# Optimization experiments

Hardware: AMD Instinct MI355X
Metric: run time of the kernel (lower is better)

The kernel has to match this reference:

```python
import jax, jax.numpy as jnp
from jax import lax
import numpy as np

D_MODEL = 1024
BATCH = 8
SEQ = 4096
DEPTH = 2

HEAD_DIM = 64
ROPE_THETA = 500000.0
PARTIAL_ROT = HEAD_DIM // 4
NORM_EPS = 1e-6
Q_BLOCK = 128

NSA_HEADS = 8
NSA_GROUPS = 2
NSA_REP = NSA_HEADS // NSA_GROUPS
CMP_LEN = 32
CMP_STRIDE = 16
CMP_HID = 4 * HEAD_DIM
SLC_LEN = 64
SLC_TOPK = 16
WIN = 512
NSA_Q_BLOCK = 32

FOX_HEADS = 8

MLA_HEADS = 8
MLA_Q_LORA = 384
MLA_KV_LORA = 256
MLA_NOPE = 64
MLA_ROPE = 32
MLA_V = 64

D_FF = 2816
CONV_W = 3

NSA_W = NSA_HEADS * HEAD_DIM
NSA_KV_W = NSA_GROUPS * HEAD_DIM
FOX_W = FOX_HEADS * HEAD_DIM
MLA_W = MLA_HEADS * MLA_V

IN_SIZES = (
    NSA_W,
    6 * NSA_KV_W,
    3 * NSA_HEADS,
    3 * FOX_W,
    FOX_HEADS,
    MLA_Q_LORA,
    MLA_KV_LORA,
    MLA_ROPE,
    3 * D_MODEL,
)
N_IN = NSA_W + 6 * NSA_KV_W + 3 * NSA_HEADS + 3 * FOX_W + FOX_HEADS + MLA_Q_LORA + MLA_KV_LORA + MLA_ROPE + 3 * D_MODEL


def rms_norm(x, g):
    xf = x.astype(jnp.float32)
    y = xf * lax.rsqrt(jnp.mean(xf * xf, axis=-1, keepdims=True) + NORM_EPS)
    return (y * g.astype(jnp.float32)).astype(x.dtype)


def rotary(x, positions, rot_dim):
    half = rot_dim // 2
    inv_freq = ROPE_THETA ** (-jnp.arange(half, dtype=jnp.float32) / half)
    ang = positions.astype(jnp.float32)[..., None] * inv_freq
    ang = ang.reshape(ang.shape[:2] + (1,) * (x.ndim - 3) + (half,))
    cos, sin = jnp.cos(ang), jnp.sin(ang)
    xr = x[..., :rot_dim].astype(jnp.float32)
    x1, x2 = xr[..., :half], xr[..., half:]
    rot = jnp.concatenate([x1 * cos - x2 * sin, x2 * cos + x1 * sin], axis=-1).astype(x.dtype)
    return jnp.concatenate([rot, x[..., rot_dim:]], axis=-1)


def masked_softmax(s, mask):
    s = jnp.where(mask, s.astype(jnp.float32), -jnp.inf)
    m = jnp.max(s, axis=-1, keepdims=True)
    m = jnp.where(jnp.isfinite(m), m, 0.0)
    p = jnp.exp(s - m)
    return p / jnp.maximum(jnp.sum(p, axis=-1, keepdims=True), 1e-30)


def causal_attention_blocked(q, k, v, scale, log_decay=None):
    B, S, H, _ = q.shape
    dv = v.shape[-1]
    k_pos = jnp.arange(S)
    F = None if log_decay is None else jnp.transpose(log_decay, (0, 2, 1))

    def block(i):
        t0 = i * Q_BLOCK
        qb = lax.dynamic_slice_in_dim(q, t0, Q_BLOCK, axis=1)
        s = jnp.einsum('bqhd,bshd->bhqs', qb, k).astype(jnp.float32) * scale
        if F is not None:
            fq = lax.dynamic_slice_in_dim(F, t0, Q_BLOCK, axis=2)
            s = s + fq[..., None] - F[:, :, None, :]
        q_pos = t0 + jnp.arange(Q_BLOCK)
        p = masked_softmax(s, k_pos[None, :] <= q_pos[:, None])
        return jnp.einsum('bhqs,bshd->bqhd', p.astype(v.dtype), v)

    out = lax.map(block, jnp.arange(S // Q_BLOCK))
    return jnp.moveaxis(out, 0, 1).reshape(B, S, H, dv)


def nsa_mixer(q, kv, gate_logits, positions, pe_k, w1_k, w2_k, pe_v, w1_v, w2_v):
    B, S, _ = q.shape
    G, R, Dh = NSA_GROUPS, NSA_REP, HEAD_DIM
    scale = Dh ** -0.5
    q = q.reshape(B, S, G, R, Dh)
    k_cmp, v_cmp, k_slc, v_slc, k_win, v_win = [t.reshape(B, S, G, Dh) for t in jnp.split(kv, 6, axis=-1)]

    n_cmp = (S - CMP_LEN) // CMP_STRIDE + 1
    blk_idx = CMP_STRIDE * np.arange(n_cmp)[:, None] + np.arange(CMP_LEN)[None, :]

    def compress(t, pe, w1, w2):
        blocks = t[:, blk_idx] + pe[:, None, :]
        blocks = jnp.transpose(blocks, (0, 1, 3, 2, 4)).reshape(B, n_cmp, G, CMP_LEN * Dh)
        return jax.nn.gelu(blocks @ w1) @ w2

    kc = compress(k_cmp, pe_k, w1_k, w2_k)
    vc = compress(v_cmp, pe_v, w1_v, w2_v)
    t_np = np.arange(S)
    cmp_end = CMP_STRIDE * np.arange(n_cmp) + CMP_LEN - 1
    s_cmp = jnp.einsum('bsgrd,bngd->bgrsn', q, kc).astype(jnp.float32) * scale
    p_cmp = masked_softmax(s_cmp, cmp_end[None, :] <= t_np[:, None])
    o_cmp = jnp.einsum('bgrsn,bngd->bsgrd', p_cmp.astype(vc.dtype), vc)

    n_slc = S // SLC_LEN
    c0 = CMP_STRIDE * np.arange(n_cmp)[:, None]
    s0 = SLC_LEN * np.arange(n_slc)[None, :]
    overlap = np.clip(np.minimum(c0 + CMP_LEN, s0 + SLC_LEN) - np.maximum(c0, s0), 0, None) / CMP_LEN
    imp = jnp.einsum('bgrsn,nj->bgsj', p_cmp, jnp.asarray(overlap, jnp.float32))
    cur = t_np // SLC_LEN
    j = np.arange(n_slc)
    forced = (j[None, :] == 0) | (j[None, :] == cur[:, None]) | (j[None, :] == cur[:, None] - 1)
    future = j[None, :] > cur[:, None]
    imp = jnp.where(forced, 1e9, jnp.where(future, -1e9, imp))
    n_top = min(SLC_TOPK, n_slc)
    _, sel = lax.top_k(imp, n_top)

    q_r = rotary(q, positions, PARTIAL_ROT)
    k_slc = rotary(k_slc, positions, PARTIAL_ROT)
    k_win = rotary(k_win, positions, PARTIAL_ROT)
    k_slc_b = jnp.transpose(k_slc.reshape(B, n_slc, SLC_LEN, G, Dh), (0, 3, 1, 2, 4))
    v_slc_b = jnp.transpose(v_slc.reshape(B, n_slc, SLC_LEN, G, Dh), (0, 3, 1, 2, 4))
    pad = ((0, 0), (WIN, 0), (0, 0), (0, 0))
    k_win_p = jnp.pad(k_win, pad)
    v_win_p = jnp.pad(v_win, pad)
    b_ix = jnp.arange(B)[:, None, None, None]
    g_ix = jnp.arange(G)[None, :, None, None]
    QB = NSA_Q_BLOCK

    def block(i):
        t0 = i * QB
        qb = lax.dynamic_slice_in_dim(q_r, t0, QB, axis=1)
        tq = t0 + jnp.arange(QB)
        idx = lax.dynamic_slice_in_dim(sel, t0, QB, axis=2)
        kg = k_slc_b[b_ix, g_ix, idx]
        vg = v_slc_b[b_ix, g_ix, idx]
        s = jnp.einsum('bqgrd,bgqnld->bgrqnl', qb, kg).astype(jnp.float32) * scale
        s_pos = idx[..., None] * SLC_LEN + jnp.arange(SLC_LEN)
        m_sel = (s_pos <= tq[None, None, :, None, None]).reshape(B, G, 1, QB, n_top * SLC_LEN)
        p = masked_softmax(s.reshape(B, G, R, QB, n_top * SLC_LEN), m_sel)
        o_s = jnp.einsum('bgrqk,bgqkd->bqgrd', p.astype(vg.dtype), vg.reshape(B, G, QB, n_top * SLC_LEN, Dh))
        kw = lax.dynamic_slice_in_dim(k_win_p, t0, QB + WIN, axis=1)
        vw = lax.dynamic_slice_in_dim(v_win_p, t0, QB + WIN, axis=1)
        s_w = jnp.einsum('bqgrd,bkgd->bgrqk', qb, kw).astype(jnp.float32) * scale
        kpos = t0 - WIN + jnp.arange(QB + WIN)
        diff = tq[:, None] - kpos[None, :]
        m_win = (kpos[None, :] >= 0) & (diff >= 0) & (diff < WIN)
        p_w = masked_softmax(s_w, m_win)
        o_w = jnp.einsum('bgrqk,bkgd->bqgrd', p_w.astype(vw.dtype), vw)
        return o_s, o_w

    o_slc, o_win = lax.map(block, jnp.arange(S // QB))
    o_slc = jnp.moveaxis(o_slc, 0, 1).reshape(B, S, G, R, Dh)
    o_win = jnp.moveaxis(o_win, 0, 1).reshape(B, S, G, R, Dh)
    g = jax.nn.sigmoid(gate_logits.astype(jnp.float32)).astype(q.dtype).reshape(B, S, G, R, 3)
    o = g[..., 0:1] * o_cmp + g[..., 1:2] * o_slc + g[..., 2:3] * o_win
    return o.reshape(B, S, NSA_W)


def fox_mixer(qkv, f_logits, b_forget):
    B, S, _ = qkv.shape
    q, k, v = [t.reshape(B, S, FOX_HEADS, HEAD_DIM) for t in jnp.split(qkv, 3, axis=-1)]
    log_f = jax.nn.log_sigmoid(f_logits.astype(jnp.float32) + b_forget.astype(jnp.float32))
    F = jnp.cumsum(log_f, axis=1)
    o = causal_attention_blocked(q, k, v, HEAD_DIM ** -0.5, F)
    return o.reshape(B, S, FOX_W)


def mla_mixer(c_q, c_kv, k_rope, positions, q_norm, w_uq, kv_norm, w_ukv):
    B, S, _ = c_q.shape
    H = MLA_HEADS
    q = (rms_norm(c_q, q_norm) @ w_uq).reshape(B, S, H, MLA_NOPE + MLA_ROPE)
    kv = (rms_norm(c_kv, kv_norm) @ w_ukv).reshape(B, S, H, MLA_NOPE + MLA_V)
    q_nope, q_pe = q[..., :MLA_NOPE], rotary(q[..., MLA_NOPE:], positions, MLA_ROPE)
    k_nope, v = kv[..., :MLA_NOPE], kv[..., MLA_NOPE:]
    k_pe = rotary(k_rope, positions, MLA_ROPE)
    qf = jnp.concatenate([q_nope, q_pe], axis=-1)
    kf = jnp.concatenate([k_nope, jnp.broadcast_to(k_pe[:, :, None, :], (B, S, H, MLA_ROPE))], axis=-1)
    o = causal_attention_blocked(qf, kf, v, (MLA_NOPE + MLA_ROPE) ** -0.5)
    return o.reshape(B, S, MLA_W)


def hybrid_mixer(x, positions, norm, w_in, b_forget, pe_k, w1_k, w2_k, pe_v, w1_v, w2_v,
                 q_norm, w_uq, kv_norm, w_ukv, w_br_nsa, w_br_fox, w_br_mla, w_out):
    B, S, D = x.shape
    h = rms_norm(x, norm)
    proj = h @ w_in
    (nsa_q, nsa_kv, nsa_g, fox_qkv, fox_f, mla_cq, mla_ckv, mla_kr, merge_g) = jnp.split(
        proj, np.cumsum(IN_SIZES)[:-1].tolist(), axis=-1)
    o_nsa = nsa_mixer(nsa_q, nsa_kv, nsa_g, positions, pe_k, w1_k, w2_k, pe_v, w1_v, w2_v)
    o_fox = fox_mixer(fox_qkv, fox_f, b_forget)
    o_mla = mla_mixer(mla_cq, mla_ckv, mla_kr, positions, q_norm, w_uq, kv_norm, w_ukv)
    gates = jax.nn.sigmoid(merge_g.astype(jnp.float32)).astype(x.dtype).reshape(B, S, 3, D)
    merged = (gates[:, :, 0] * (o_nsa @ w_br_nsa)
              + gates[:, :, 1] * (o_fox @ w_br_fox)
              + gates[:, :, 2] * (o_mla @ w_br_mla))
    return merged @ w_out


def conv_ffn(x, norm, w_up, conv_w, conv_b, w_down):
    S = x.shape[1]
    h = rms_norm(x, norm)
    u, v = jnp.split(h @ w_up, 2, axis=-1)
    up = jnp.pad(u, ((0, 0), (CONV_W - 1, 0), (0, 0)))
    uc = sum(conv_w[k] * up[:, k:k + S] for k in range(CONV_W)) + conv_b
    return (jax.nn.silu(uc) * v) @ w_down


def setup_inputs(seed: int = 0) -> dict:
    key = jax.random.key(seed)
    ks = jax.random.split(key, 32)
    f32 = jnp.float32
    L = DEPTH

    def nrm(i, shape, scale):
        return jax.random.normal(ks[i], shape, f32) * scale

    x = nrm(0, (BATCH, SEQ, D_MODEL), 1.0)
    positions = (jax.random.randint(ks[1], (BATCH, 1), 0, 1024, dtype=jnp.int32)
                 + jnp.arange(SEQ, dtype=jnp.int32)[None, :])
    return {
        "x": x,
        "positions": positions,
        "mix_norm": 1.0 + nrm(2, (L, D_MODEL), 0.02),
        "w_in": nrm(3, (L, D_MODEL, N_IN), D_MODEL ** -0.5),
        "b_forget": jax.random.uniform(ks[4], (L, FOX_HEADS), f32, 2.0, 6.0),
        "cmp_pe_k": nrm(5, (L, CMP_LEN, HEAD_DIM), 0.1),
# ... rest of the reference not shown
```

## Files before the change

### kernel.hip

```cpp
#include <hip/hip_runtime.h>
#include <hip/hip_cooperative_groups.h>
#include <stdint.h>
#include <stdio.h>
#include <type_traits>
namespace cg = cooperative_groups;

#ifndef ONE_LAUNCH
#define ONE_LAUNCH 1

#endif

#define DI __device__ __forceinline__
typedef unsigned short bf16_t;
typedef short bf16x8 __attribute__((ext_vector_type(8)));
typedef float f32x4 __attribute__((ext_vector_type(4)));
typedef float f32x16 __attribute__((ext_vector_type(16)));
typedef float f32x2 __attribute__((ext_vector_type(2)));
typedef __bf16 bfx2 __attribute__((ext_vector_type(2)));
typedef unsigned u32x4 __attribute__((ext_vector_type(4)));
typedef unsigned u32x2 __attribute__((ext_vector_type(2)));
typedef unsigned long long u64;

constexpr int T_ = 32768, S_ = 4096, NB_ = 8, D_ = 1024, DFF_ = 2816, NIN_ = 6592;
constexpr float EPS_ = 1e-6f;
// ... 568 lines not shown
    for (int s = 0; s < nsub; ++s) { const f32x4 a = score(s); mx = fmaxf(mx, fmaxf(fmaxf(a[0], a[1]), fmaxf(a[2], a[3]))); }
    mx = fmaxf(mx, __shfl_xor(mx, 16)); mx = fmaxf(mx, __shfl_xor(mx, 32));
    if (mx == -INFINITY) mx = 0.f;
    float sum = 0.f;
#pragma unroll 1
    for (int s = 0; s < nsub; ++s) { const f32x4 a = score(s); sum += (ex2(a[0] - mx) + ex2(a[1] - mx)) + (ex2(a[2] - mx) + ex2(a[3] - mx)); }
    sum += __shfl_xor(sum, 16); sum += __shfl_xor(sum, 32);
    const float inv = 1.f / fmaxf(sum, 1e-30f);
    f32x4 oacc[4];
#pragma unroll
    for (int j = 0; j < 4; ++j) oacc[j] = (f32x4){0.f, 0.f, 0.f, 0.f};
#pragma unroll
    for (int c = 0; c < 8; ++c) {
      asm volatile("" ::: "memory");
      if (2 * c < nsub) {
        f32x4 pa = score(2 * c), pb = {-INFINITY, -INFINITY, -INFINITY, -INFINITY};
        if (2 * c + 1 < nsub) pb = score(2 * c + 1);
#pragma unroll
        for (int r = 0; r < 4; ++r) { pa[r] = ex2(pa[r] - mx) * inv; pb[r] = ex2(pb[r] - mx) * inv; }
        impa[2 * c] += pa[0] + pa[1] + pa[2] + 0.5f * pa[3]; p3a[2 * c] += pa[3];
        impa[2 * c + 1] += pb[0] + pb[1] + pb[2] + 0.5f * pb[3]; p3a[2 * c + 1] += pb[3];
        const u32x4 pw = {pk2(pa[0], pa[1]), pk2(pa[2], pa[3]), pk2(pb[0], pb[1]), pk2(pb[2], pb[3])};
        const bf16x8 pf = __builtin_bit_cast(bf16x8, pw);
#pragma unroll
        for (int j = 0; j < 4; ++j) {
          const bf16_t* vr = vcs + (j * 16 + l15) * VC_LD + c * 32 + quad * 4;
          const u32x2 lo = *(const u32x2*)vr, hi = *(const u32x2*)(vr + 16);
          const u32x4 vw = {lo[0], lo[1], hi[0], hi[1]};
          oacc[j] = mfma16(__builtin_bit_cast(bf16x8, vw), pf, oacc[j]);
        }
      }
    }
    const float g0 = gts[head * 3 + 0];
    bf16_t* op = (bf16_t*)(p.ws + O_ONSA) + trow * 512 + head * 64 + quad * 4;
#pragma unroll
    for (int j = 0; j < 4; ++j) store4(op + j * 16, oacc[j], g0);
  }
  __syncthreads();
  float* myimp = imps + wid * 1024 + l15 * 64;
  const int cur = tq >> 6;
#pragma unroll
  for (int s = 0; s < 16; ++s) {
    const float up = __shfl(p3a[s], (lane + 48) & 63);
    const float up0 = s ? __shfl(p3a[s ? s - 1 : 0], (lane + 48) & 63) : 0.f;
    const float prev = quad ? up : up0;
    float v = impa[s] + 0.5f * prev;
    const int j = 4 * s + quad;
    if (j == 0 || j == cur || j == cur - 1) v = 1e9f; else if (j > cur) v = -1e9f;
    myimp[j] = v;
  }
  __syncthreads();
  u64* sel = (u64*)(p.ws + O_SEL) + (size_t)(b * 2 + g) * S_ + t0 + wid * 16;
#pragma unroll 1
  for (int q = 0; q < 16; ++q) {
    const float mine = imps[wid * 1024 + q * 64 + lane]; int rank = 0;
#pragma unroll
    for (int i = 0; i < 64; ++i) { const float v = __uint_as_float(__builtin_amdgcn_readlane(__float_as_uint(mine), i)); rank += (v > mine || (v == mine && i < lane)) ? 1 : 0; }
    const u64 m = __ballot(rank < 16);
    if (lane == 0) sel[q] = m;
  }
  __syncthreads();
}
constexpr int PC_ITEMS = NB_ * 2 * 32;
DI void phase_c(const Params& p, unsigned char* smem) { for (int it = blockIdx.x; it < PC_ITEMS; it += gridDim.x) cmp_item(p, it, smem); }

enum { M_FOX = 0, M_MLA = 1, M_WIN = 2, M_SLC = 3 };
template <int MODE> struct ACfg { static constexpr int DQK = MODE == M_MLA ? 96 : 64, KLD = DQK + 8, NKC = DQK / 8 * 64, KCH = (NKC + NTHR - 1) / NTHR, K_ELEMS = 64 * KLD, V_ELEMS = 64 * 72, STAGE = K_ELEMS + V_ELEMS + 128; };
struct AState { f32x16 o[2]; f32x16 mr; float m, l; };

template <int MODE>
DI void flash_pass(AState& st, const bf16x8* qf, u64 tmask, u64 wmask,
                   const bf16_t* kbase, size_t kld, const bf16_t* kpe, const bf16_t* vtbase, const float* fbias,
                   int tq, u64 mysel, bf16_t* smem) {
  typedef ACfg<MODE> C;
  const int tid = TIDX(), lane = tid & 63, l31 = lane & 31, half = lane >> 5;
  u32x4 rk[C::KCH], rv; float rf = 0.f;
  auto gload = [&](int j) {
    const int k0 = j * 64;
#pragma unroll
    for (int i = 0; i < C::KCH; ++i) {
      const int c = tid + NTHR * i;
      if (c < C::NKC) {
        if constexpr (MODE == M_MLA) { const int key = c / 12, dc = c % 12; rk[i] = dc < 8 ? *(const u32x4*)(kbase + (size_t)(k0 + key) * kld + dc * 8) : *(const u32x4*)(kpe + (size_t)(k0 + key) * 32 + (dc - 8) * 8); }
        else { const int key = c >> 3, dc = c & 7; rk[i] = *(const u32x4*)(kbase + (size_t)(k0 + key) * kld + dc * 8); }
      }
    }
    { const int d = tid >> 3, kc = tid & 7; rv = *(const u32x4*)(vtbase + (size_t)d * S_ + k0 + kc * 8); }
    if constexpr (MODE == M_FOX) { if (tid < 64) rf = fbias[k0 + tid]; }
  };
  auto sstore = [&](int buf) {
    bf16_t* Ks = smem + buf * C::STAGE; bf16_t* Vs = Ks + C::K_ELEMS;
#pragma unroll
    for (int i = 0; i < C::KCH; ++i) {
      const int c = tid + NTHR * i;
      if (c < C::NKC) {
        if constexpr (MODE == M_MLA) { const int key = c / 12, dc = c % 12; *(u32x4*)(Ks + key * C::KLD + dc * 8) = rk[i]; }
        else { const int key = c >> 3, dc = c & 7; *(u32x4*)(Ks + key * C::KLD + dc * 8) = rk[i]; }
      }
    }
    {
      const int d = tid >> 3, kc = tid & 7, cgp = kc >> 1, a = kc & 1;
      bf16_t* dst = Vs + d * 72 + cgp * 16 + 4 * a;
      *(u32x2*)dst = (u32x2){rv[0], rv[1]}; *(u32x2*)(dst + 8) = (u32x2){rv[2], rv[3]};
    }
    if constexpr (MODE == M_FOX) { if (tid < 64) ((float*)(Vs + C::V_ELEMS))[tid] = rf; }
  };
  u64 tm = tmask;
  if (tm == 0) return;
  int j = __builtin_ctzll(tm); tm &= tm - 1;
  gload(j); sstore(0); __syncthreads();
  int buf = 0;
  const int tmin = __builtin_amdgcn_readfirstlane(tq - l31), tmax = tmin + 31;
  while (true) {
    const int jn = tm ? __builtin_ctzll(tm) : -1; if (tm) tm &= tm - 1;
    if (jn >= 0) gload(jn);
    bool active = (wmask >> j) & 1;
    if constexpr (MODE == M_SLC) active = active && __any((mysel >> j) & 1);
    if (active) {
      const bf16_t* Ks = smem + buf * C::STAGE; const bf16_t* Vs = Ks + C::K_ELEMS;
      f32x16 s0 = st.mr, s1 = st.mr;
      const bf16_t* kr = Ks + l31 * C::KLD + half * 8;
#pragma unroll
      for (int ks = 0; ks < C::DQK / 16; ++ks) {
        s0 = mfma32(*(const bf16x8*)(kr + ks * 16), qf[ks], s0);
        s1 = mfma32(*(const bf16x8*)(kr + 32 * C::KLD + ks * 16), qf[ks], s1);
      }
      const int k0 = j * 64;
      if constexpr (MODE == M_FOX) {
        const float* fb = (const float*)(Vs + C::V_ELEMS) + 4 * half;
#pragma unroll
        for (int g4 = 0; g4 < 4; ++g4) {
          const f32x4 b0 = *(const f32x4*)(fb + 8 * g4), b1 = *(const f32x4*)(fb + 32 + 8 * g4);
#pragma unroll
          for (int r = 0; r < 4; ++r) { s0[4 * g4 + r] += b0[r]; s1[4 * g4 + r] += b1[r]; }
        }
      }
      bool need = k0 + 63 > tmin;
      if constexpr (MODE == M_WIN) need = need || (k0 <= tmax - 512);
      if constexpr (MODE == M_SLC) {
        if (!need) {
          const bool rsel = ((mysel >> j) & 1) != 0;
          if (!__all(rsel)) {
#pragma unroll
            for (int r = 0; r < 16; ++r) { s0[r] = rsel ? s0[r] : -INFINITY; s1[r] = rsel ? s1[r] : -INFINITY; }
          }
        }
      }
      if (need) {
        const bool rowok = MODE == M_SLC ? ((mysel >> j) & 1) != 0 : true;
#pragma unroll
        for (int r = 0; r < 16; ++r) {
          const int key = k0 + (r & 3) + 8 * (r >> 2) + 4 * half;
          bool ok0 = rowok && key <= tq, ok1 = rowok && key + 32 <= tq;
          if constexpr (MODE == M_WIN) { ok0 = ok0 && (tq - key < 512); ok1 = ok1 && (tq - key - 32 < 512); }
          s0[r] = ok0 ? s0[r] : -INFINITY; s1[r] = ok1 ? s1[r] : -INFINITY;
        }
      }
      int im = (int)0x80000000;
#pragma unroll
      for (int r = 0; r < 16; ++r) im = max(im, max(__float_as_int(s0[r]), __float_as_int(s1[r])));
      im = max(im, __shfl_xor(im, 32));
      constexpr int TBITS = 0x41200000;
      if (__any(im > TBITS)) {
        const float d = im > TBITS ? __int_as_float(im) : 0.f;
        const float a = ex2(-d);
#pragma unroll
        for (int r = 0; r < 16; ++r) { s0[r] -= d; s1[r] -= d; st.o[0][r] *= a; st.o[1][r] *= a; }
        st.l *= a; st.m += d;
#pragma unroll
        for (int r = 0; r < 16; ++r) st.mr[r] = -st.m;
      }
      float sum = 0.f;
#pragma unroll
      for (int r = 0; r < 16; ++r) { s0[r] = ex2(s0[r]); s1[r] = ex2(s1[r]); sum += s0[r] + s1[r]; }
      st.l += sum;
      const bf16_t* vr = Vs + l31 * 72 + half * 8;
#pragma unroll
      for (int c = 0; c < 4; ++c) {
        u32x4 pw;
        if (c < 2) pw = (u32x4){pk2(s0[8 * c + 0], s0[8 * c + 1]), pk2(s0[8 * c + 2], s0[8 * c + 3]), pk2(s0[8 * c + 4], s0[8 * c + 5]), pk2(s0[8 * c + 6], s0[8 * c + 7])};
        else pw = (u32x4){pk2(s1[8 * (c - 2) + 0], s1[8 * (c - 2) + 1]), pk2(s1[8 * (c - 2) + 2], s1[8 * (c - 2) + 3]), pk2(s1[8 * (c - 2) + 4], s1[8 * (c - 2) + 5]), pk2(s1[8 * (c - 2) + 6], s1[8 * (c - 2) + 7])};
        const bf16x8 pf = __builtin_bit_cast(bf16x8, pw);
        st.o[0] = mfma32(*(const bf16x8*)(vr + c * 16), pf, st.o[0]);
        st.o[1] = mfma32(*(const bf16x8*)(vr + 32 * 72 + c * 16), pf, st.o[1]);
      }
    }
    if (jn >= 0) sstore(buf ^ 1);
    __syncthreads();
    if (jn < 0) break;
    j = jn; buf ^= 1;
  }
}
DI void astate_init(AState& s) {
#pragma unroll
  for (int r = 0; r < 16; ++r) { s.o[0][r] = 0.f; s.o[1][r] = 0.f; }
#pragma unroll
  for (int r = 0; r < 16; ++r) s.mr[r] = 0.f;
  s.m = 0.f; s.l = 0.f;
}
DI u64 lowbits(int n) { return n >= 64 ? ~0ull : ((1ull << n) - 1ull); }

template <int MODE> DI void dense_attn_item(const Params& p, int b, int h, int qt, bf16_t* smem) {
  const int lane = TIDX() & 63, wid = TIDX() >> 6, l31 = lane & 31, half = lane >> 5;
  const int t0 = qt * 256, tq = t0 + wid * 32 + l31; const size_t trow = (size_t)b * S_ + tq;
  constexpr int NQ = ACfg<MODE>::DQK / 16;
  bf16x8 qf[NQ];
  const bf16_t* qp = MODE == M_FOX ? (const bf16_t*)(p.ws + O_FOXQ) + trow * 512 + h * 64 : (const bf16_t*)(p.ws + O_MLAQ) + trow * 768 + h * 96;
#pragma unroll
  for (int ks = 0; ks < NQ; ++ks) qf[ks] = *(const bf16x8*)(qp + ks * 16 + half * 8);
  AState st; astate_init(st);
  const u64 tmask = lowbits(4 * qt + 4), wmask = lowbits(((t0 + wid * 32 + 31) >> 6) + 1);
  if constexpr (MODE == M_FOX)
    flash_pass<M_FOX>(st, qf, tmask, wmask, (const bf16_t*)(p.ws + O_FOXK) + (size_t)b * S_ * 512 + h * 64, 512, nullptr,
                      (const bf16_t*)(p.ws + O_FOXVT) + (size_t)(b * 8 + h) * 64 * S_, (const float*)(p.ws + O_F2) + (size_t)(b * 8 + h) * S_, tq, 0ull, smem);
  else
    flash_pass<M_MLA>(st, qf, tmask, wmask, (const bf16_t*)(p.ws + O_MLAKN) + (size_t)b * S_ * 512 + h * 64, 512, (const bf16_t*)(p.ws + O_MLAKPE) + (size_t)b * S_ * 32,
                      (const bf16_t*)(p.ws + O_MLAVT) + (size_t)(b * 8 + h) * 64 * S_, nullptr, tq, 0ull, smem);
  const float l = st.l + __shfl_xor(st.l, 32), inv = 1.f / fmaxf(l, 1e-30f);
  bf16_t* op = (bf16_t*)qp;
#pragma unroll
  for (int dt = 0; dt < 2; ++dt)
#pragma unroll
    for (int g4 = 0; g4 < 4; ++g4) {
      const int d = dt * 32 + g4 * 8 + half * 4;
      *(u32x2*)(op + d) = (u32x2){pk2(st.o[dt][4 * g4] * inv, st.o[dt][4 * g4 + 1] * inv), pk2(st.o[dt][4 * g4 + 2] * inv, st.o[dt][4 * g4 + 3] * inv)};
    }
}
DI void nsa_attn_item(const Params& p, int b, int g, int qt, bf16_t* smem) {
  const int lane = TIDX() & 63, wid = TIDX() >> 6, l31 = lane & 31, half = lane >> 5;
  const int t0 = qt * 64, tw0 = t0 + (wid >> 2) * 32, tq = tw0 + l31, head = g * 4 + (wid & 3); const size_t trow = (size_t)b * S_ + tq;
  bf16x8 qf[4];
  const bf16_t* qp = (const bf16_t*)(p.ws + O_NSAQ) + trow * 512 + head * 64;
#pragma unroll
  for (int ks = 0; ks < 4; ++ks) qf[ks] = *(const bf16x8*)(qp + ks * 16 + half * 8);
  {
    const float* rp = (const float*)(p.ws + O_ROPE8) + trow * 16;
    u32x4 me = __builtin_bit_cast(u32x4, qf[0]), ot;
#pragma unroll
    for (int e = 0; e < 4; ++e) ot[e] = __shfl_xor(me[e], 32);
    unsigned res[4];
#pragma unroll
    for (int e = 0; e < 4; ++e) {
      float o2[2];
#pragma unroll
      for (int u = 0; u < 2; ++u) {
        const int f = 2 * e + u; const float cs = rp[2 * f], sn = rp[2 * f + 1];
        const float a = bf2f((bf16_t)(u ? me[e] >> 16 : me[e] & 0xffffu)), o = bf2f((bf16_t)(u ? ot[e] >> 16 : ot[e] & 0xffffu));
        o2[u] = half == 0 ? a * cs - o * sn : a * cs + o * sn;
      }
      res[e] = pk2(o2[0], o2[1]);
    }
    qf[0] = __builtin_bit_cast(bf16x8, (u32x4){res[0], res[1], res[2], res[3]});
  }
  const float* gts = (const float*)(p.ws + O_GATES) + trow * 24 + head * 3;
  const int cur = t0 >> 6;
  f32x16 res[2];
  {
    AState st; astate_init(st);
    const int first = t0 >= 511 ? (t0 - 511) >> 6 : 0, firstw = tw0 >= 511 ? (tw0 - 511) >> 6 : 0;
    const u64 tmask = lowbits(cur + 1) & ~lowbits(first), wmask = lowbits(cur + 1) & ~lowbits(firstw);
    flash_pass<M_WIN>(st, qf, tmask, wmask, (const bf16_t*)(p.ws + O_KWIN) + (size_t)b * S_ * 128 + g * 64, 128, nullptr,
                      (const bf16_t*)(p.ws + O_VWINT) + (size_t)(b * 2 + g) * 64 * S_, nullptr, tq, 0ull, smem);
    const float l = st.l + __shfl_xor(st.l, 32), sc = gts[2] / fmaxf(l, 1e-30f);
#pragma unroll
    for (int r = 0; r < 16; ++r) { res[0][r] = st.o[0][r] * sc; res[1][r] = st.o[1][r] * sc; }
  }
  {
    AState st; astate_init(st);
    const u64* selp = (const u64*)(p.ws + O_SEL) + (size_t)(b * 2 + g) * S_;
    const u64 mysel = selp[tq];
    const u64 m64 = selp[t0 + lane];
    unsigned lo = (unsigned)m64, hi = (unsigned)(m64 >> 32);
#pragma unroll
    for (int o = 32; o >= 1; o >>= 1) { lo |= __shfl_xor(lo, o); hi |= __shfl_xor(hi, o); }
    const u64 um = (((u64)(unsigned)__builtin_amdgcn_readfirstlane(hi) << 32) | (u64)(unsigned)__builtin_amdgcn_readfirstlane(lo)) & lowbits(cur + 1);
    flash_pass<M_SLC>(st, qf, um, um, (const bf16_t*)(p.ws + O_KSLC) + (size_t)b * S_ * 128 + g * 64, 128, nullptr,
                      (const bf16_t*)(p.ws + O_VSLCT) + (size_t)(b * 2 + g) * 64 * S_, nullptr, tq, mysel, smem);
    const float l = st.l + __shfl_xor(st.l, 32), sc = gts[1] / fmaxf(l, 1e-30f);
#pragma unroll
    for (int r = 0; r < 16; ++r) { res[0][r] += st.o[0][r] * sc; res[1][r] += st.o[1][r] * sc; }
  }
  bf16_t* op = (bf16_t*)(p.ws + O_ONSA) + trow * 512 + head * 64;
#pragma unroll
  for (int dt = 0; dt < 2; ++dt)
#pragma unroll
    for (int g4 = 0; g4 < 4; ++g4) {
      const int d = dt * 32 + g4 * 8 + half * 4;
      const u32x2 oc = *(const u32x2*)(op + d);
      const float c0 = bf2f((bf16_t)(oc[0] & 0xffffu)), c1 = bf2f((bf16_t)(oc[0] >> 16)), c2 = bf2f((bf16_t)(oc[1] & 0xffffu)), c3 = bf2f((bf16_t)(oc[1] >> 16));
      *(u32x2*)(op + d) = (u32x2){pk2(res[dt][4 * g4] + c0, res[dt][4 * g4 + 1] + c1), pk2(res[dt][4 * g4 + 2] + c2, res[dt][4 * g4 + 3] + c3)};
    }
}
constexpr int PD_ITEMS = 16 * 192;
DI void phase_d(const Params& p, unsigned char* smem) {
  for (int it = blockIdx.x; it < PD_ITEMS; it += gridDim.x) {
    const int r = it / 192, w = it % 192, qt = 15 - r;
    if (w < 64) dense_attn_item<M_MLA>(p, w >> 3, w & 7, qt, (bf16_t*)smem);
    else if (w < 128) dense_attn_item<M_FOX>(p, (w - 64) >> 3, (w - 64) & 7, qt, (bf16_t*)smem);
    else { const int i = w - 128, bg = i & 15, q4 = i >> 4; nsa_attn_item(p, bg >> 1, bg & 1, qt * 4 + q4, (bf16_t*)smem); }
  }
}

DI void merge_tile(const Params& p, int layer, int tm, int tn, bf16_t* smem) {
  typedef GemmLds<4, 2> L;
  const bf16_t* wl = (const bf16_t*)(p.ws + O_W) + (size_t)layer * W_LAYER;
  const int tid = TIDX(), lane = tid & 63, wid = tid >> 6, wm = wid >> 2, wn = wid & 3, l15 = lane & 15, quad = lane >> 4;
  f32x4 mg[4][2]; zero_acc<4, 2>(mg);
  f32x4 acc[4][2]; zero_acc<4, 2>(acc);
  unsigned* gsp = (unsigned*)((unsigned char*)smem + 2 * L::STAGE * 2) + tid;
  const bf16_t* la; const bf16_t* lb; unsigned lald, lbld; int laks, lnk;
  auto get_seg = [&](int sg) {
    const int br = sg >> 1;
    if ((sg & 1) == 0) { la = (const bf16_t*)(p.ws + O_XG) + (size_t)tm * 128 * D_; lald = D_; laks = 64; lb = wl + W_G + ((size_t)br * 1024 + tn * 128) * D_; lbld = D_; lnk = 16; }
    else {
      lald = br == 2 ? 768u : 512u; laks = br == 2 ? 96 : 64; lnk = 8; lbld = 512u;
      la = (const bf16_t*)(p.ws + (br == 0 ? O_ONSA : br == 1 ? O_FOXQ : O_MLAQ)) + (size_t)tm * 128 * lald;
      lb = wl + (br == 0 ? W_BN : br == 1 ? W_BF : W_BM) + (size_t)tn * 128 * 512;
    }
  };
  unsigned pa[2], pb[2]; u32x4 ra[2], rb[2];
  auto set_offsets = [&]() {
#pragma unroll
    for (int i = 0; i < 2; ++i) { const int c = tid + NTHR * i; pa[i] = (unsigned)(c >> 3) * lald + (c & 7) * 8; pb[i] = (unsigned)(c >> 3) * lbld + (c & 7) * 8; }
  };
  int ls = 0, lkt = 0;
  get_seg(0); set_offsets();
  auto gload_next = [&]() {
    const bf16_t* ab = la + (size_t)lkt * laks; const bf16_t* bb = lb + (size_t)lkt * 64;
#pragma unroll
    for (int i = 0; i < 2; ++i) { ra[i] = *(const u32x4*)(ab + pa[i]); rb[i] = *(const u32x4*)(bb + pb[i]); }
    if (++lkt == lnk) {
      if (ls + 1 < 6) { ++ls; lkt = 0; get_seg(ls); set_offsets(); } else lkt = lnk - 1;
    }
  };
  auto sstore = [&](int buf) {
    bf16_t* As = smem + buf * L::STAGE; bf16_t* Bs = As + L::A_ELEMS;
#pragma unroll
    for (int i = 0; i < 2; ++i) { const int c = tid + NTHR * i; *(u32x4*)(As + (c >> 3) * LDT + (c & 7) * 8) = ra[i]; *(u32x4*)(Bs + (c >> 3) * LDT + (c & 7) * 8) = rb[i]; }
  };
  gload_next(); sstore(0); gload_next(); __syncthreads();
  int buf = 0;
#pragma unroll 1
  for (int sg = 0; sg < 6; ++sg) {
    const int nk = (sg & 1) ? 8 : 16;
#pragma unroll 1
    for (int kt = 0; kt < nk; ++kt) {
      sstore(buf ^ 1);
      gload_next();
      __builtin_amdgcn_sched_barrier(0);
      const bf16_t* As = smem + buf * L::STAGE + (wm * 64 + l15) * LDT + quad * 8;
      const bf16_t* Bs = smem + buf * L::STAGE + L::A_ELEMS + (wn * 32 + l15) * LDT + quad * 8;
#pragma unroll
      for (int ks = 0; ks < 2; ++ks) {
        bf16x8 b[2];
#pragma unroll
        for (int j = 0; j < 2; ++j) b[j] = *(const bf16x8*)(Bs + j * 16 * LDT + ks * 32);
#pragma unroll
        for (int i = 0; i < 4; ++i) {
          const bf16x8 a = *(const bf16x8*)(As + i * 16 * LDT + ks * 32);
#pragma unroll
          for (int j = 0; j < 2; ++j) acc[i][j] = mfma16(b[j], a, acc[i][j]);
        }
      }
      __syncthreads();
      buf ^= 1;
    }
    if ((sg & 1) == 0) {
#pragma unroll
      for (int i = 0; i < 4; ++i) {
        const float rs = rstd_from16((const float*)(p.ws + O_SSQ) + (size_t)(tm * 128 + wm * 64 + i * 16 + l15) * 16, 1.f / 1024.f);
#pragma unroll
        for (int j = 0; j < 2; ++j) {
          gsp[((i * 2 + j) * 2 + 0) * NTHR] = pk2(sigmoidf_(acc[i][j][0] * rs), sigmoidf_(acc[i][j][1] * rs));
          gsp[((i * 2 + j) * 2 + 1) * NTHR] = pk2(sigmoidf_(acc[i][j][2] * rs), sigmoidf_(acc[i][j][3] * rs));
        }
      }
    } else {
#pragma unroll
      for (int i = 0; i < 4; ++i)
#pragma unroll
        for (int j = 0; j < 2; ++j) {
          const unsigned w0 = gsp[((i * 2 + j) * 2 + 0) * NTHR], w1 = gsp[((i * 2 + j) * 2 + 1) * NTHR];
          mg[i][j][0] += bf2f((bf16_t)(w0 & 0xffffu)) * acc[i][j][0];
          mg[i][j][1] += bf2f((bf16_t)(w0 >> 16)) * acc[i][j][1];
          mg[i][j][2] += bf2f((bf16_t)(w1 & 0xffffu)) * acc[i][j][2];
          mg[i][j][3] += bf2f((bf16_t)(w1 >> 16)) * acc[i][j][3];
        }
    }
    zero_acc<4, 2>(acc);
  }
  bf16_t* stg = (bf16_t*)((unsigned char*)smem + 106496 + wid * 5120);
#pragma unroll
  for (int i = 0; i < 4; ++i)
#pragma unroll
    for (int j = 0; j < 2; ++j) *(u32x2*)(stg + (i * 16 + l15) * 40 + j * 16 + quad * 4) = (u32x2){pk2(mg[i][j][0], mg[i][j][1]), pk2(mg[i][j][2], mg[i][j][3])};
  stage_out<64, 32, 40>(stg, (bf16_t*)(p.ws + O_MERGED) + (size_t)(tm * 128 + wm * 64) * D_ + tn * 128 + wn * 32, (size_t)D_, lane);
}
DI void phase_e(const Params& p, int layer, unsigned char* smem) {
  xcd_tiles(32, 8, [&](int tm, int tn) { merge_tile(p, layer, tm, tn, (bf16_t*)smem); });
}

DI void resid_tile(const Params& p, const bf16_t* A, int K, const bf16_t* W, const float* xold, const float* gnext, int tm, int tn, bf16_t* smem) {
  f32x4 acc[8][4]; zero_acc<8, 4>(acc);
  RowPtr ap{A + (size_t)tm * 256 * K, (size_t)K}, bp{W + (size_t)tn * 256 * K, (size_t)K};
  gemm_main<8, 4, true>(acc, ap, 64, bp, 64, K / 64, smem);
  const int lane = TIDX() & 63, wid = TIDX() >> 6, wm = wid >> 2, wn = wid & 3, l15 = lane & 15, quad = lane >> 4;
  bf16_t* stg = smem + wid * STG_WAVE;
#pragma unroll
  for (int i = 0; i < 8; ++i) {
    const int t = tm * 256 + wm * 128 + i * 16 + l15, c0 = tn * 256 + wn * 64 + quad * 4; float s = 0.f;
#pragma unroll
    for (int j = 0; j < 4; ++j) {
      const size_t off = (size_t)t * D_ + c0 + j * 16;
      const f32x4 xn = *(const f32x4*)(xold + off) + acc[i][j];
      *(f32x4*)(p.out + off) = xn;
      s += xn[0] * xn[0] + xn[1] * xn[1] + xn[2] * xn[2] + xn[3] * xn[3];
      if (gnext) { const f32x4 gv = *(const f32x4*)(gnext + c0 + j * 16); *(u32x2*)(stg + (i * 16 + l15) * STG_LD + j * 16 + quad * 4) = (u32x2){pk2(xn[0] * gv[0], xn[1] * gv[1]), pk2(xn[2] * gv[2], xn[3] * gv[3])}; }
    }
    s += __shfl_xor(s, 16); s += __shfl_xor(s, 32);
    if (quad == 0) ((float*)(p.ws + O_SSQ))[(size_t)t * 16 + tn * 4 + wn] = s;
  }
  if (gnext) stage_out<128, 64, STG_LD>(stg, (bf16_t*)(p.ws + O_XG) + (size_t)(tm * 256 + wm * 128) * D_ + tn * 256 + wn * 64, (size_t)D_, lane);
  __syncthreads();
}
DI void phase_f(const Params& p, int layer, unsigned char* smem) {
  const bf16_t* wl = (const bf16_t*)(p.ws + O_W) + (size_t)layer * W_LAYER;
  xcd_tiles(16, 4, [&](int tm, int tn) { resid_tile(p, (const bf16_t*)(p.ws + O_MERGED), 1024, wl + W_OUT, layer == 0 ? p.x : p.out, p.ffn_norm + layer * D_, tm, tn, (bf16_t*)smem); });
}
DI void phase_h(const Params& p, int layer, unsigned char* smem) {
  const bf16_t* wl = (const bf16_t*)(p.ws + O_W) + (size_t)layer * W_LAYER;
  xcd_tiles(16, 4, [&](int tm, int tn) { resid_tile(p, (const bf16_t*)(p.ws + O_ACT), DFF_, wl + W_DN, p.out, layer == 0 ? p.mix_norm + D_ : nullptr, tm, tn, (bf16_t*)smem); });
}

struct UpRowPtr { const bf16_t* base; int s0;
  DI unsigned operator()(int r) const { const int s = s0 + r; return (unsigned)((s < 0 || s >= S_) ? 0 : s) * (unsigned)D_; }
  DI bool ok(int r) const { const int s = s0 + r; return s >= 0 && s < S_; } };
constexpr int PG_MT = 17;
DI void ffnup_tile(const Params& p, int layer, int b, int mt, int tn, bf16_t* smem) {
  const bf16_t* wl = (const bf16_t*)(p.ws + O_W) + (size_t)layer * W_LAYER;
  f32x4 acc[8][4]; zero_acc<8, 4>(acc);
  const int s0 = 254 * mt - 2;
  UpRowPtr ap{(const bf16_t*)(p.ws + O_XG) + (size_t)b * S_ * D_, s0}; RowPtr bp{wl + W_UP + (size_t)tn * 256 * D_, (size_t)D_};
  gemm_main<8, 4, true>(acc, ap, 64, bp, 64, 16, smem);
  const int tid = TIDX(), lane = tid & 63, wid = tid >> 6, wm = wid >> 2, wn = wid & 3, l15 = lane & 15, quad = lane >> 4;
  constexpr int LDU = 136; bf16_t* U = smem; bf16_t* V = smem + 256 * LDU;
  {
    bf16_t* dstb = (wn < 2 ? U : V) + (wn & 1) * 64 + quad * 4;
#pragma unroll
    for (int i = 0; i < 8; ++i) {
      const int row = wm * 128 + i * 16 + l15, s = s0 + row;
      const float rs = (s >= 0 && s < S_) ? rstd_from16((const float*)(p.ws + O_SSQ) + ((size_t)b * S_ + s) * 16, 1.f / 1024.f) : 0.f;
#pragma unroll
      for (int j = 0; j < 4; ++j) store4(dstb + row * LDU + j * 16, acc[i][j], rs);
    }
  }
  __syncthreads();
  {
    const int cc = tid & 15, cg0 = tn * 128 + cc * 8;
    const float* cw = p.conv_w + (size_t)layer * 3 * DFF_ + cg0; const float* cbp = p.conv_b + (size_t)layer * DFF_ + cg0;
    float w0[8], w1[8], w2[8], cb[8];
#pragma unroll
    for (int e = 0; e < 8; ++e) { w0[e] = cw[e]; w1[e] = cw[DFF_ + e]; w2[e] = cw[2 * DFF_ + e]; cb[e] = cbp[e]; }
    bf16_t* act = (bf16_t*)(p.ws + O_ACT);
#pragma unroll 2
    for (int it = 0; it < 8; ++it) {
      const int row = it * 32 + (tid >> 4), s = s0 + row;
      if (row >= 2 && s < S_) {
        const u32x4 u0 = *(const u32x4*)(U + (row - 2) * LDU + cc * 8), u1 = *(const u32x4*)(U + (row - 1) * LDU + cc * 8), u2 = *(const u32x4*)(U + row * LDU + cc * 8), vv = *(const u32x4*)(V + row * LDU + cc * 8);
        unsigned o[4];
#pragma unroll
        for (int e = 0; e < 4; ++e) {
          float r2[2];
#pragma unroll
          for (int h = 0; h < 2; ++h) {
            const int k = 2 * e + h;
            const float a0 = bf2f((bf16_t)(h ? u0[e] >> 16 : u0[e] & 0xffffu)), a1 = bf2f((bf16_t)(h ? u1[e] >> 16 : u1[e] & 0xffffu)), a2 = bf2f((bf16_t)(h ? u2[e] >> 16 : u2[e] & 0xffffu)), vx = bf2f((bf16_t)(h ? vv[e] >> 16 : vv[e] & 0xffffu));
            const float uc = w0[k] * a0 + w1[k] * a1 + w2[k] * a2 + cb[k];
            r2[h] = uc * sigmoidf_(uc) * vx;
          }
          o[e] = pk2(r2[0], r2[1]);
        }
        __builtin_nontemporal_store((u32x4){o[0], o[1], o[2], o[3]}, (u32x4*)(act + ((size_t)b * S_ + s) * DFF_ + cg0));
      }
    }
  }
  __syncthreads();
}
DI void phase_g(const Params& p, int layer, unsigned char* smem) {
  xcd_tiles(PG_MT, 22, [&](int tmg, int tn) { ffnup_tile(p, layer, tmg / PG_MT, tmg % PG_MT, tn, (bf16_t*)smem); });
}

DI void phase_final(const Params& p) {
  const int lane = TIDX() & 63, wid = TIDX() >> 6;
  for (int it = blockIdx.x; it < T_ / 8; it += gridDim.x) {
    const int t = it * 8 + wid; const float rs = rstd_from16((const float*)(p.ws + O_SSQ) + (size_t)t * 16, 1.f / 1024.f);
    float* xr = p.out + (size_t)t * D_;
#pragma unroll
    for (int c = 0; c < 4; ++c) { const int k = c * 256 + lane * 4; const f32x4 v = *(const f32x4*)(xr + k), gv = *(const f32x4*)(p.final_norm + k); *(f32x4*)(xr + k) = v * rs * gv; }
  }
}

#define XB_TMO      128
#define XB_XCNT(j)  (256  + 64 * (j))
#define XB_XSUB(j)  (1280 + 64 * (j))
#define XB_XGEN(j)  (2304 + 64 * (j))
#define XB_TOP      3328
#define XB_TOPGEN   3392
#define XCD_BAR_WORDS 3456
#define XB_SPIN_CAP (1u << 22)
#define LAS __attribute__((address_space(3)))
DI unsigned xb_ld(unsigned* p)              { return __hip_atomic_load(p, __ATOMIC_RELAXED, __HIP_MEMORY_SCOPE_AGENT); }
DI unsigned xb_add(unsigned* p, unsigned v) { return __hip_atomic_fetch_add(p, v, __ATOMIC_RELAXED, __HIP_MEMORY_SCOPE_AGENT); }
DI unsigned xb_xcc_id() { return (unsigned)__builtin_amdgcn_s_getreg((3 << 11) | 20) & 0xFu; }
#define XB_SPIN(cond, bar) do { unsigned _sp = 0; while (cond) { __builtin_amdgcn_s_sleep(1); \
    if ((++_sp & 255u) == 0u) { if (xb_ld(&(bar)[XB_TMO])) break; if (_sp > XB_SPIN_CAP) { atomicAdd(&(bar)[XB_TMO], 1u); break; } } } } while (0)
struct XcdBarrier { unsigned* bar; unsigned x; volatile LAS unsigned* st; };
DI XcdBarrier xcd_barrier_post(unsigned* bar, volatile LAS unsigned* st) {
  XcdBarrier b; b.bar = bar; b.x = xb_xcc_id(); b.st = st;
  if (threadIdx.x == 0) (void)xb_add(&bar[XB_XCNT(b.x)], 1u);
  return b;
}
DI void xcd_barrier_complete(unsigned* bar, unsigned x, unsigned& nloc, unsigned& nx) {
  const unsigned G = gridDim.x * gridDim.y * gridDim.z;
  unsigned sum, cnt, mine, sp = 0u;
  for (;;) {
    sum = 0u; cnt = 0u; mine = 0u;
#pragma unroll
    for (unsigned j = 0; j < 16; ++j) { const unsigned c = xb_ld(&bar[XB_XCNT(j)]); sum += c; cnt += (c > 0u) ? 1u : 0u; mine = (j == x) ? c : mine; }
    if (sum == G) break;
    __builtin_amdgcn_s_sleep(1);
    if ((++sp & 255u) == 0u) { if (xb_ld(&bar[XB_TMO])) break; if (sp > XB_SPIN_CAP) { atomicAdd(&bar[XB_TMO], 1u); break; } }
  }
  nloc = mine > 0u ? mine : 1u; nx = cnt > 0u ? cnt : 1u;
}
DI void xcd_barrier(const XcdBarrier& b) {
  asm volatile("s_waitcnt vmcnt(0)" ::: "memory");
  __syncthreads();
  if (threadIdx.x == 0) {
    unsigned* bar = b.bar;
    __builtin_amdgcn_s_waitcnt(0);
    unsigned nloc = b.st[0], nx = b.st[1];
    if (nloc == 0u) { xcd_barrier_complete(bar, b.x, nloc, nx); b.st[0] = nloc; b.st[1] = nx; }
    const unsigned old = xb_add(&bar[XB_XSUB(b.x)], 1u);
    const unsigned gen = old / nloc;
    if (old + 1u == (gen + 1u) * nloc) {
      __builtin_amdgcn_fence(__ATOMIC_RELEASE, "agent");
      asm volatile("s_waitcnt vmcnt(0)" ::: "memory");
      const unsigned og = xb_add(&bar[XB_TOP], 1u);
      const unsigned tg = og / nx;
      if (og + 1u == (tg + 1u) * nx) xb_add(&bar[XB_TOPGEN], 1u);
      else XB_SPIN(xb_ld(&bar[XB_TOPGEN]) == tg, bar);
      __builtin_amdgcn_fence(__ATOMIC_ACQUIRE, "agent");
      xb_add(&bar[XB_XGEN(b.x)], 1u);
      asm volatile("s_waitcnt vmcnt(0)" ::: "memory");
    } else {
      XB_SPIN(xb_ld(&bar[XB_XGEN(b.x)]) == gen, bar);
      __builtin_amdgcn_fence(__ATOMIC_ACQUIRE, "agent");
      asm volatile("s_waitcnt vmcnt(0)" ::: "memory");
    }
  }
  __syncthreads();
}
DI void run_phase(const Params& p, int ph, unsigned char* smem) {
  if (ph == 0) { phase_prep(p, smem); return; }
  if (ph == 17) { phase_final(p); return; }
  const int layer = (ph - 1) >> 3, s = (ph - 1) & 7;
#ifdef PROBE_DUP
  if ((PROBE_DUP >> s) & 1) {
    switch (s) { case 0: phase_inproj(p, layer, smem); break; case 1: phase_b(p, layer, smem); break; case 2: phase_c(p, smem); break; case 4: phase_e(p, layer, smem); break; case 6: phase_g(p, layer, smem); break; default: break; }
    __syncthreads();
  }
#endif
  switch (s) {
    case 0: phase_inproj(p, layer, smem); break;
    case 1: phase_b(p, layer, smem); break;
    case 2: phase_c(p, smem); break;
    case 3: phase_d(p, smem); break;
    case 4: phase_e(p, layer, smem); break;
    case 5: phase_f(p, layer, smem); break;
    case 6: phase_g(p, layer, smem); break;
    default: phase_h(p, layer, smem); break;
  }
}
constexpr int N_PHASES = 18;

#if ONE_LAUNCH
template <int PH> DI void run_all(const Params& p, unsigned char* smem, cg::grid_group& grid, const XcdBarrier& xb) {
  run_phase(p, PH, smem);
  if constexpr (PH + 1 < N_PHASES) {
    if constexpr (PH == 0) grid.sync(); else xcd_barrier(xb);
    run_all<PH + 1>(p, smem, grid, xb);
  }
}
__global__ void __launch_bounds__(NTHR, 2) mega_kernel(Params p) {
  __shared__ __attribute__((aligned(16))) unsigned char smem[SMEM_BYTES];
  __shared__ uint4 xb_words;
  if (threadIdx.x == 0) xb_words = make_uint4(0u, 0u, 0u, 0u);
  __syncthreads();
  const XcdBarrier xb = xcd_barrier_post((unsigned*)(p.ws + O_BAR), (volatile LAS unsigned*)&xb_words);
  cg::grid_group grid = cg::this_grid();
  run_all<0>(p, smem, grid, xb);
}
#else
template <int PH> __global__ void __launch_bounds__(NTHR, 2) phase_kernel(Params p) {
  __shared__ __attribute__((aligned(16))) unsigned char smem[SMEM_BYTES];
  run_phase(p, PH, smem);
}
template <int PH> static void launch_phases(const Params& p, hipStream_t stream) {
  hipLaunchKernelGGL((phase_kernel<PH>), dim3(256), dim3(NTHR), 0, stream, p);
  if constexpr (PH + 1 < N_PHASES) launch_phases<PH + 1>(p, stream);
}
#endif

extern "C" void kernel_launch(void* const* d_in, const int* in_sizes, int n_in, void* d_out, int out_size, void* d_ws, size_t ws_size, hipStream_t stream) {
  if (ws_size < O_END || n_in < 25) { fprintf(stderr, "workspace too small: %zu < %zu\n", ws_size, (size_t)O_END); return; }
  Params p{};
  p.x = (const float*)d_in[0]; p.pos = (const int*)d_in[1]; p.mix_norm = (const float*)d_in[2]; p.w_in = (const float*)d_in[3]; p.b_forget = (const float*)d_in[4];
  p.pe_k = (const float*)d_in[5]; p.w1_k = (const float*)d_in[6]; p.w2_k = (const float*)d_in[7]; p.pe_v = (const float*)d_in[8]; p.w1_v = (const float*)d_in[9]; p.w2_v = (const float*)d_in[10];
  p.q_norm = (const float*)d_in[11]; p.w_uq = (const float*)d_in[12]; p.kv_norm = (const float*)d_in[13]; p.w_ukv = (const float*)d_in[14];
  p.wbr_nsa = (const float*)d_in[15]; p.wbr_fox = (const float*)d_in[16]; p.wbr_mla = (const float*)d_in[17]; p.w_out = (const float*)d_in[18];
  p.ffn_norm = (const float*)d_in[19]; p.w_up = (const float*)d_in[20]; p.conv_w = (const float*)d_in[21]; p.conv_b = (const float*)d_in[22]; p.w_down = (const float*)d_in[23]; p.final_norm = (const float*)d_in[24];
  p.out = (float*)d_out; p.ws = (unsigned char*)d_ws;
#if ONE_LAUNCH
  static int grid_blocks = 0;
  if (!grid_blocks) {
    int dev = 0, cus = 0, per_cu = 0;
    hipGetDevice(&dev); hipDeviceGetAttribute(&cus, hipDeviceAttributeMultiprocessorCount, dev);
    hipOccupancyMaxActiveBlocksPerMultiprocessor(&per_cu, mega_kernel, NTHR, 0);
    if (per_cu > 1) per_cu = 1;
    grid_blocks = cus * per_cu;
  }
  hipMemsetAsync(p.ws + O_BAR, 0, XCD_BAR_WORDS * 4, stream);
  void* args[] = {&p};
  hipError_t e = hipLaunchCooperativeKernel((void*)mega_kernel, dim3(grid_blocks), dim3(NTHR), args, 0, stream);
  if (e != hipSuccess) fprintf(stderr, "cooperative launch failed: %s (grid %d)\n", hipGetErrorString(e), grid_blocks);
#else
  launch_phases<0>(p, stream);
#endif
}
```

Baseline: 6.219 ms.

## Double merge-tile rows to 256 and pack sigmoid gates as 8-bit in LDS

The gated-merge GEMM tile grows from 128 to 256 rows per block, so each weight tile loaded into LDS is reused across twice as many token rows. To fit the doubled accumulator and gate state, the per-channel sigmoid gates are stored in LDS as 8-bit fixed-point values instead of bf16. The phase therefore launches half as many tiles, which may leave compute units idle. Storing gates at 1/255 resolution also adds quantisation error to the merged output.

```diff
diff --git a/kernel.hip b/kernel.hip
--- a/kernel.hip
+++ b/kernel.hip
@@ -894,33 +894,32 @@
 }
 
 DI void merge_tile(const Params& p, int layer, int tm, int tn, bf16_t* smem) {
-  typedef GemmLds<4, 2> L;
+  typedef GemmLds<8, 2> L;
   const bf16_t* wl = (const bf16_t*)(p.ws + O_W) + (size_t)layer * W_LAYER;
   const int tid = TIDX(), lane = tid & 63, wid = tid >> 6, wm = wid >> 2, wn = wid & 3, l15 = lane & 15, quad = lane >> 4;
-  f32x4 mg[4][2]; zero_acc<4, 2>(mg);
-  f32x4 acc[4][2]; zero_acc<4, 2>(acc);
+  f32x4 mg[8][2]; zero_acc<8, 2>(mg);
+  f32x4 acc[8][2]; zero_acc<8, 2>(acc);
   unsigned* gsp = (unsigned*)((unsigned char*)smem + 2 * L::STAGE * 2) + tid;
   const bf16_t* la; const bf16_t* lb; unsigned lald, lbld; int laks, lnk;
   auto get_seg = [&](int sg) {
     const int br = sg >> 1;
-    if ((sg & 1) == 0) { la = (const bf16_t*)(p.ws + O_XG) + (size_t)tm * 128 * D_; lald = D_; laks = 64; lb = wl + W_G + ((size_t)br * 1024 + tn * 128) * D_; lbld = D_; lnk = 16; }
+    if ((sg & 1) == 0) { la = (const bf16_t*)(p.ws + O_XG) + (size_t)tm * 256 * D_; lald = D_; laks = 64; lb = wl + W_G + ((size_t)br * 1024 + tn * 128) * D_; lbld = D_; lnk = 16; }
     else {
       lald = br == 2 ? 768u : 512u; laks = br == 2 ? 96 : 64; lnk = 8; lbld = 512u;
-      la = (const bf16_t*)(p.ws + (br == 0 ? O_ONSA : br == 1 ? O_FOXQ : O_MLAQ)) + (size_t)tm * 128 * lald;
+      la = (const bf16_t*)(p.ws + (br == 0 ? O_ONSA : br == 1 ? O_FOXQ : O_MLAQ)) + (size_t)tm * 256 * lald;
       lb = wl + (br == 0 ? W_BN : br == 1 ? W_BF : W_BM) + (size_t)tn * 128 * 512;
     }
   };
-  unsigned pa[2], pb[2]; u32x4 ra[2], rb[2];
-  auto set_offsets = [&]() {
-#pragma unroll
-    for (int i = 0; i < 2; ++i) { const int c = tid + NTHR * i; pa[i] = (unsigned)(c >> 3) * lald + (c & 7) * 8; pb[i] = (unsigned)(c >> 3) * lbld + (c & 7) * 8; }
-  };
+  unsigned pa0, pb0; u32x4 ra[4], rb[2];
+  auto set_offsets = [&]() { pa0 = (unsigned)(tid >> 3) * lald + (tid & 7) * 8; pb0 = (unsigned)(tid >> 3) * lbld + (tid & 7) * 8; };
   int ls = 0, lkt = 0;
   get_seg(0); set_offsets();
   auto gload_next = [&]() {
     const bf16_t* ab = la + (size_t)lkt * laks; const bf16_t* bb = lb + (size_t)lkt * 64;
 #pragma unroll
-    for (int i = 0; i < 2; ++i) { ra[i] = *(const u32x4*)(ab + pa[i]); rb[i] = *(const u32x4*)(bb + pb[i]); }
+    for (int i = 0; i < 4; ++i) ra[i] = *(const u32x4*)(ab + pa0 + (size_t)i * 64 * lald);
+#pragma unroll
+    for (int i = 0; i < 2; ++i) rb[i] = *(const u32x4*)(bb + pb0 + (size_t)i * 64 * lbld);
     if (++lkt == lnk) {
       if (ls + 1 < 6) { ++ls; lkt = 0; get_seg(ls); set_offsets(); } else lkt = lnk - 1;
     }
@@ -928,7 +927,9 @@
   auto sstore = [&](int buf) {
     bf16_t* As = smem + buf * L::STAGE; bf16_t* Bs = As + L::A_ELEMS;
 #pragma unroll
-    for (int i = 0; i < 2; ++i) { const int c = tid + NTHR * i; *(u32x4*)(As + (c >> 3) * LDT + (c & 7) * 8) = ra[i]; *(u32x4*)(Bs + (c >> 3) * LDT + (c & 7) * 8) = rb[i]; }
+    for (int i = 0; i < 4; ++i) { const int c = tid + NTHR * i; *(u32x4*)(As + (c >> 3) * LDT + (c & 7) * 8) = ra[i]; }
+#pragma unroll
+    for (int i = 0; i < 2; ++i) { const int c = tid + NTHR * i; *(u32x4*)(Bs + (c >> 3) * LDT + (c & 7) * 8) = rb[i]; }
   };
   gload_next(); sstore(0); gload_next(); __syncthreads();
   int buf = 0;
@@ -940,15 +941,16 @@
       sstore(buf ^ 1);
       gload_next();
       __builtin_amdgcn_sched_barrier(0);
-      const bf16_t* As = smem + buf * L::STAGE + (wm * 64 + l15) * LDT + quad * 8;
+      const bf16_t* As = smem + buf * L::STAGE + (wm * 128 + l15) * LDT + quad * 8;
       const bf16_t* Bs = smem + buf * L::STAGE + L::A_ELEMS + (wn * 32 + l15) * LDT + quad * 8;
 #pragma unroll
       for (int ks = 0; ks < 2; ++ks) {
+        if (ks == 1) asm volatile("" ::: "memory");
         bf16x8 b[2];
 #pragma unroll
         for (int j = 0; j < 2; ++j) b[j] = *(const bf16x8*)(Bs + j * 16 * LDT + ks * 32);
 #pragma unroll
-        for (int i = 0; i < 4; ++i) {
+        for (int i = 0; i < 8; ++i) {
           const bf16x8 a = *(const bf16x8*)(As + i * 16 * LDT + ks * 32);
 #pragma unroll
           for (int j = 0; j < 2; ++j) acc[i][j] = mfma16(b[j], a, acc[i][j]);
@@ -958,38 +960,43 @@
       buf ^= 1;
     }
     if ((sg & 1) == 0) {
-#pragma unroll
-      for (int i = 0; i < 4; ++i) {
-        const float rs = rstd_from16((const float*)(p.ws + O_SSQ) + (size_t)(tm * 128 + wm * 64 + i * 16 + l15) * 16, 1.f / 1024.f);
+      const int t2 = TIDX(), row0 = tm * 256 + ((t2 >> 8) & 1) * 128 + (t2 & 15);
+#pragma unroll
+      for (int i = 0; i < 8; ++i) {
+        asm volatile("" ::: "memory");
+        const float rs = rstd_from16((const float*)(p.ws + O_SSQ) + (size_t)(row0 + i * 16) * 16, 1.f / 1024.f);
 #pragma unroll
         for (int j = 0; j < 2; ++j) {
-          gsp[((i * 2 + j) * 2 + 0) * NTHR] = pk2(sigmoidf_(acc[i][j][0] * rs), sigmoidf_(acc[i][j][1] * rs));
-          gsp[((i * 2 + j) * 2 + 1) * NTHR] = pk2(sigmoidf_(acc[i][j][2] * rs), sigmoidf_(acc[i][j][3] * rs));
+          unsigned w = 0;
+#pragma unroll
+          for (int r = 0; r < 4; ++r) w |= (unsigned)__float2int_rn(sigmoidf_(acc[i][j][r] * rs) * 255.f) << (8 * r);
+          gsp[(i * 2 + j) * NTHR] = w;
         }
       }
     } else {
 #pragma unroll
-      for (int i = 0; i < 4; ++i)
+      for (int i = 0; i < 8; ++i)
 #pragma unroll
         for (int j = 0; j < 2; ++j) {
-          const unsigned w0 = gsp[((i * 2 + j) * 2 + 0) * NTHR], w1 = gsp[((i * 2 + j) * 2 + 1) * NTHR];
-          mg[i][j][0] += bf2f((bf16_t)(w0 & 0xffffu)) * acc[i][j][0];
-          mg[i][j][1] += bf2f((bf16_t)(w0 >> 16)) * acc[i][j][1];
-          mg[i][j][2] += bf2f((bf16_t)(w1 & 0xffffu)) * acc[i][j][2];
-          mg[i][j][3] += bf2f((bf16_t)(w1 >> 16)) * acc[i][j][3];
+          asm volatile("" ::: "memory");
+          const unsigned w = gsp[(i * 2 + j) * NTHR];
+#pragma unroll
+          for (int r = 0; r < 4; ++r) mg[i][j][r] += (float)((w >> (8 * r)) & 0xffu) * (1.f / 255.f) * acc[i][j][r];
         }
     }
-    zero_acc<4, 2>(acc);
-  }
-  bf16_t* stg = (bf16_t*)((unsigned char*)smem + 106496 + wid * 5120);
-#pragma unroll
-  for (int i = 0; i < 4; ++i)
-#pragma unroll
-    for (int j = 0; j < 2; ++j) *(u32x2*)(stg + (i * 16 + l15) * 40 + j * 16 + quad * 4) = (u32x2){pk2(mg[i][j][0], mg[i][j][1]), pk2(mg[i][j][2], mg[i][j][3])};
-  stage_out<64, 32, 40>(stg, (bf16_t*)(p.ws + O_MERGED) + (size_t)(tm * 128 + wm * 64) * D_ + tn * 128 + wn * 32, (size_t)D_, lane);
+    zero_acc<8, 2>(acc);
+  }
+  const int t3 = TIDX(), lane3 = t3 & 63, wid3 = t3 >> 6;
+  bf16_t* stg = smem + wid3 * (128 * 40);
+#pragma unroll
+  for (int i = 0; i < 8; ++i)
+#pragma unroll
+    for (int j = 0; j < 2; ++j) *(u32x2*)(stg + (i * 16 + (lane3 & 15)) * 40 + j * 16 + (lane3 >> 4) * 4) = (u32x2){pk2(mg[i][j][0], mg[i][j][1]), pk2(mg[i][j][2], mg[i][j][3])};
+  stage_out<128, 32, 40>(stg, (bf16_t*)(p.ws + O_MERGED) + (size_t)(tm * 256 + (wid3 >> 2) * 128) * D_ + tn * 128 + (wid3 & 3) * 32, (size_t)D_, lane3);
+  __syncthreads();
 }
 DI void phase_e(const Params& p, int layer, unsigned char* smem) {
-  xcd_tiles(32, 8, [&](int tm, int tn) { merge_tile(p, layer, tm, tn, (bf16_t*)smem); });
+  xcd_tiles(16, 8, [&](int tm, int tn) { merge_tile(p, layer, tm, tn, (bf16_t*)smem); });
 }
 
 DI void resid_tile(const Params& p, const bf16_t* A, int K, const bf16_t* W, const float* xold, const float* gnext, int tm, int tn, bf16_t* smem) {
```

Result: faster. 6.070 ms (-2.4%).
